# Performance work log

Hardware: AMD Instinct MI355X
Metric: run time of the kernel (lower is better)

The kernel has to match this reference:

```python
"""Hybrid bidirectional encoder trunk: DEPTH layers, each a single pre-norm mixer sub-layer.

Each layer: adaLN(c) shift/scale on RMSNorm(x) -> one combined input projection whose
columns are partitioned among four parallel token mixers (A windowed GQA with sink,
B LongNet dilated mixture, C QK-normed dense GQA with 2-D axial rotary, D 2-D
neighbourhood attention with relative bias), each with its own SiLU gate path ->
per-branch projection to D_MODEL -> per-channel sigmoid merge gates (Griffin style)
-> one output projection -> adaLN gate -> residual add. Final RMSNorm.

Inputs: x (BATCH, SEQ, D_MODEL), c (BATCH, D_MODEL); per-layer parameters stacked on a
leading DEPTH axis. Output: (BATCH, SEQ, D_MODEL).
"""
import jax, jax.numpy as jnp
from jax import lax

D_MODEL = 2048
BATCH = 2
SEQ = 8192
DEPTH = 4

HEAD_DIM = 128
ROPE_THETA = 10000.0
GRID_W = 64
BLOCK = 128
EPS = 1e-6
NEG_INF = -1e30
A_HEADS = 4
A_KV = 2
A_WINDOW = 128
B_HEADS = 4
B_KV = 4
B_PATTERNS = ((128, 1), (512, 4), (2048, 16))
C_HEADS = 4
C_KV = 2
D_HEADS = 4
D_KV = 4
NA_ROWS = 8
NA_COLS = 16

MIXER_HEADS = ((A_HEADS, A_KV), (B_HEADS, B_KV), (C_HEADS, C_KV), (D_HEADS, D_KV))
N_BRANCH = 4
BRANCH_W = A_HEADS * HEAD_DIM
IN_COLS = sum((2 * h + 2 * kv) * HEAD_DIM for h, kv in MIXER_HEADS)


def rms_norm(x, g):
    xf = x.astype(jnp.float32)
    y = xf * lax.rsqrt(jnp.mean(xf * xf, axis=-1, keepdims=True) + EPS)
    return (y * g.astype(jnp.float32)).astype(x.dtype)


def rope_tables(pos, dim):
    inv = ROPE_THETA ** (-jnp.arange(0, dim, 2, dtype=jnp.float32) / dim)
    ang = pos.astype(jnp.float32)[:, None] * inv[None, :]
    ang = jnp.concatenate([ang, ang], axis=-1)
    return (jnp.cos(ang), jnp.sin(ang))


def apply_rope(x, cos, sin):
    xf = x.astype(jnp.float32)
    x1, x2 = jnp.split(xf, 2, axis=-1)
    return (xf * cos + jnp.concatenate([-x2, x1], axis=-1) * sin).astype(x.dtype)


def apply_axial_rope(x, cos_r, sin_r, cos_c, sin_c):
    half = x.shape[-1] // 2
    return jnp.concatenate([apply_rope(x[..., :half], cos_r, sin_r),
                            apply_rope(x[..., half:], cos_c, sin_c)], axis=-1)


def column_split_points():
    points, total = [], 0
    for heads, kv in MIXER_HEADS:
        for width in (heads * HEAD_DIM, kv * HEAD_DIM, kv * HEAD_DIM, heads * HEAD_DIM):
            total += width
            points.append(total)
    return points[:-1]


def to_q_heads(t, n_kv):
    b, s, _ = t.shape
    return t.reshape(b, s, n_kv, -1, HEAD_DIM).transpose(0, 2, 3, 1, 4)


def to_kv_heads(t):
    b, s, _ = t.shape
    return t.reshape(b, s, -1, HEAD_DIM).transpose(0, 2, 1, 3)


def merge_heads(y):
    return jnp.moveaxis(y, -2, 1).reshape(y.shape[0], y.shape[-2], -1)


def banded_attention(q, k, v, reach, sink=None):
    """Bidirectional band attention |s - t| <= reach in query blocks of BLOCK.
    q: (N, Hkv, G, L, hd); k, v: (N, Hkv, L, hd). Returns out (N, Hkv, G, L, hd), lse (N, Hkv, G, L).
    sink: optional (Hkv, G) per-head logit added to every softmax denominator."""
    n, hkv, g, length, hd = q.shape
    blk = min(BLOCK, length)
    nb = -(-length // blk)
    lp = nb * blk
    qb = jnp.pad(q, ((0, 0), (0, 0), (0, 0), (0, lp - length), (0, 0))).reshape(n, hkv, g, nb, blk, hd)
    pad_kv = ((0, 0), (0, 0), (reach, lp - length + reach), (0, 0))
    kp = jnp.pad(k, pad_kv)
    vp = jnp.pad(v, pad_kv)
    span = blk + 2 * reach
    idx = jnp.arange(nb)[:, None] * blk + jnp.arange(span)[None, :]
    kband = kp[:, :, idx]
    vband = vp[:, :, idx]
    kpos = (idx - reach)[:, None, :]
    qpos = (jnp.arange(nb)[:, None] * blk + jnp.arange(blk)[None, :])[:, :, None]
    mask = (jnp.abs(qpos - kpos) <= reach) & (kpos >= 0) & (kpos < length)
    s = jnp.einsum('nhgbqd,nhbkd->nhgbqk', qb, kband).astype(jnp.float32) * (hd ** -0.5)
    s = jnp.where(mask, s, NEG_INF)
    m = jnp.max(s, axis=-1)
    if sink is not None:
        sink_b = sink.astype(jnp.float32)[None, :, :, None, None]
        m = jnp.maximum(m, sink_b)
    p = jnp.exp(s - m[..., None])
    den = jnp.sum(p, axis=-1)
    if sink is not None:
        den = den + jnp.exp(sink_b - m)
    o = jnp.einsum('nhgbqk,nhbkd->nhgbqd', p.astype(v.dtype), vband).astype(jnp.float32) / den[..., None]
    o = o.reshape(n, hkv, g, lp, hd)[:, :, :, :length].astype(q.dtype)
    lse = (m + jnp.log(den)).reshape(n, hkv, g, lp)[..., :length]
    return o, lse


def dilated_attention(q, k, v):
    """LongNet-style mixture of dilations, centred windows. q: (B, Hkv, G, S, hd).
    Pattern (window, d): keys at t + j*d, |j*d| <= window/2, gathered by stride as the
    residue-class subsequences; outputs combined with weights proportional to softmax denominators."""
    bsz, hkv, g, seq, hd = q.shape
    outs, lses = [], []
    for window, dil in B_PATTERNS:
        reach = (window // 2) // dil
        length = seq // dil
        qd = q.reshape(bsz, hkv, g, length, dil, hd).transpose(0, 4, 1, 2, 3, 5).reshape(bsz * dil, hkv, g, length, hd)
        kd = k.reshape(bsz, hkv, length, dil, hd).transpose(0, 3, 1, 2, 4).reshape(bsz * dil, hkv, length, hd)
        vd = v.reshape(bsz, hkv, length, dil, hd).transpose(0, 3, 1, 2, 4).reshape(bsz * dil, hkv, length, hd)
        o, lse = banded_attention(qd, kd, vd, reach)
        outs.append(o.reshape(bsz, dil, hkv, g, length, hd).transpose(0, 2, 3, 4, 1, 5).reshape(bsz, hkv, g, seq, hd))
        lses.append(lse.reshape(bsz, dil, hkv, g, length).transpose(0, 2, 3, 4, 1).reshape(bsz, hkv, g, seq))
    w = jax.nn.softmax(jnp.stack(lses, axis=0), axis=0)
    return jnp.sum(w[..., None] * jnp.stack(outs, axis=0).astype(jnp.float32), axis=0).astype(q.dtype)


def dense_block_attention(q, k, v):
    """Full bidirectional GQA swept over BLOCK-query blocks. q: (B, Hkv, G, S, hd); k, v: (B, Hkv, S, hd)."""
    bsz, hkv, g, seq, hd = q.shape
    nb = seq // BLOCK
    qb = jnp.moveaxis(q.reshape(bsz, hkv, g, nb, BLOCK, hd), 3, 0)

    def attend(qi):
        s = jnp.einsum('nhgqd,nhkd->nhgqk', qi, k).astype(jnp.float32) * (hd ** -0.5)
        p = jax.nn.softmax(s, axis=-1)
        return jnp.einsum('nhgqk,nhkd->nhgqd', p.astype(v.dtype), v)

    o = lax.map(attend, qb)
    return jnp.moveaxis(o, 0, 3).reshape(bsz, hkv, g, seq, hd)


def neighbourhood_attention(q, k, v, rel_bias, rows):
    """2-D neighbourhood attention on the (rows, GRID_W) grid with a kr x kc clamped window
    and learned per-head bias over the 2-D offset. q, k, v: (B, H, S, hd); rel_bias: (H, 2*NA_ROWS-1, 2*NA_COLS-1)."""
    bsz, heads, seq, hd = q.shape
    kr = min(NA_ROWS, rows)
    kc = min(NA_COLS, GRID_W)
    qg = q.reshape(bsz, heads, rows, GRID_W, hd)
    kg = k.reshape(bsz, heads, rows, GRID_W, hd)
    vg = v.reshape(bsz, heads, rows, GRID_W, hd)
    r = jnp.arange(rows)
    col = jnp.arange(GRID_W)
    row_start = jnp.clip(r - kr // 2, 0, rows - kr)
    row_idx = row_start[:, None] + jnp.arange(kr)[None, :]
    col_start = jnp.clip(col - kc // 2, 0, GRID_W - kc)
    col_mask = (col[None, :] >= col_start[:, None]) & (col[None, :] < col_start[:, None] + kc)
    kblk = kg[:, :, row_idx].reshape(bsz, heads, rows, kr * GRID_W, hd)
    vblk = vg[:, :, row_idx].reshape(bsz, heads, rows, kr * GRID_W, hd)
    dr = row_idx - r[:, None]
    dc = jnp.clip(col[None, :] - col[:, None], -(NA_COLS - 1), NA_COLS - 1)
    bias = rel_bias[:, (dr + NA_ROWS - 1)[:, None, :, None], (dc + NA_COLS - 1)[None, :, None, :]]
    bias = bias.reshape(heads, rows, GRID_W, kr * GRID_W).astype(jnp.float32)
    mask = jnp.broadcast_to(col_mask[:, None, :], (GRID_W, kr, GRID_W)).reshape(GRID_W, kr * GRID_W)
    s = jnp.einsum('bhrqd,bhrkd->bhrqk', qg, kblk).astype(jnp.float32) * (hd ** -0.5) + bias
    s = jnp.where(mask, s, NEG_INF)
    p = jax.nn.softmax(s, axis=-1)
    o = jnp.einsum('bhrqk,bhrkd->bhrqd', p.astype(v.dtype), vblk)
    return o.reshape(bsz, heads, seq, hd)


def setup_inputs(seed: int = 0) -> dict:
    key = jax.random.key(seed)
    ks = jax.random.split(key, 14)
    nrm = jax.random.normal
    f32 = jnp.float32
    return {
        "x": nrm(ks[0], (BATCH, SEQ, D_MODEL), f32),
        "c": nrm(ks[1], (BATCH, D_MODEL), f32),
        "norm_g": 1.0 + 0.02 * nrm(ks[2], (DEPTH, D_MODEL), f32),
        "w_ada": nrm(ks[3], (DEPTH, D_MODEL, 3 * D_MODEL), f32) * D_MODEL ** -0.5,
        "b_ada": 0.01 * nrm(ks[4], (DEPTH, 3 * D_MODEL), f32),
        "w_in": nrm(ks[5], (DEPTH, D_MODEL, IN_COLS), f32) * D_MODEL ** -0.5,
        "a_sink": nrm(ks[6], (DEPTH, A_HEADS), f32),
        "c_q_norm": 1.0 + 0.02 * nrm(ks[7], (DEPTH, HEAD_DIM), f32),
        "c_k_norm": 1.0 + 0.02 * nrm(ks[8], (DEPTH, HEAD_DIM), f32),
        "d_rel_bias": 0.1 * nrm(ks[9], (DEPTH, D_HEADS, 2 * NA_ROWS - 1, 2 * NA_COLS - 1), f32),
        "w_gate_merge": nrm(ks[10], (DEPTH, D_MODEL, N_BRANCH * D_MODEL), f32) * D_MODEL ** -0.5,
        "w_branch": nrm(ks[11], (DEPTH, N_BRANCH, BRANCH_W, D_MODEL), f32) * BRANCH_W ** -0.5,
        "w_out": nrm(ks[12], (DEPTH, D_MODEL, D_MODEL), f32) * D_MODEL ** -0.5,
        "final_g": 1.0 + 0.02 * nrm(ks[13], (D_MODEL,), f32),
    }


def reference(x, c, norm_g, w_ada, b_ada, w_in, a_sink, c_q_norm, c_k_norm, d_rel_bias, w_gate_merge, w_branch, w_out, final_g):
    bsz, seq, dm = x.shape
    rows = seq // GRID_W
    pos = jnp.arange(seq, dtype=jnp.int32)
    cos1, sin1 = rope_tables(pos, HEAD_DIM)
    axial = rope_tables(pos // GRID_W, HEAD_DIM // 2) + rope_tables(pos % GRID_W, HEAD_DIM // 2)
    split_points = column_split_points()
    cond = jax.nn.silu(c)
    for layer in range(DEPTH):
        shift, scale, gate = jnp.split(cond @ w_ada[layer] + b_ada[layer], 3, axis=-1)
        h = rms_norm(x, norm_g[layer]) * (1.0 + scale[:, None, :]) + shift[:, None, :]
        (qa, ka, va, ga, qb, kb, vb, gb, qc, kc, vc, gc, qd, kd, vd, gd) = jnp.split(h @ w_in[layer], split_points, axis=-1)
        ya, _ = banded_attention(apply_rope(to_q_heads(qa, A_KV), cos1, sin1),
                                 apply_rope(to_kv_heads(ka), cos1, sin1), to_kv_heads(va),
                                 A_WINDOW, a_sink[layer].reshape(A_KV, A_HEADS // A_KV))
        yb = dilated_attention(apply_rope(to_q_heads(qb, B_KV), cos1, sin1),
                               apply_rope(to_kv_heads(kb), cos1, sin1), to_kv_heads(vb))
        yc = dense_block_attention(apply_axial_rope(rms_norm(to_q_heads(qc, C_KV), c_q_norm[layer]), *axial),
                                   apply_axial_rope(rms_norm(to_kv_heads(kc), c_k_norm[layer]), *axial),
                                   to_kv_heads(vc))
        yd = neighbourhood_attention(to_kv_heads(qd), to_kv_heads(kd), to_kv_heads(vd), d_rel_bias[layer], rows)
        branches = jnp.stack([merge_heads(ya) * jax.nn.silu(ga), merge_heads(yb) * jax.nn.silu(gb),
                              merge_heads(yc) * jax.nn.silu(gc), merge_heads(yd) * jax.nn.silu(gd)], axis=2)
        proj = jnp.einsum('bsnw,nwd->bsnd', branches, w_branch[layer])
        merge_gate = jax.nn.sigmoid((h @ w_gate_merge[layer]).reshape(bsz, seq, N_BRANCH, dm))
        x = x + gate[:, None, :] * (jnp.sum(merge_gate * proj, axis=2) @ w_out[layer])
    return rms_norm(x, final_g)
```

## Files before the change

### kernel.hip

```cpp
#include <hip/hip_runtime.h>
#include <hip/hip_bf16.h>
#include <hip/hip_cooperative_groups.h>
#include <cstdio>
#include <cstdint>
#include <cmath>
namespace cg = cooperative_groups;

#define LAS __attribute__((address_space(3)))
typedef unsigned short bf16_t;
typedef short bf16x8 __attribute__((ext_vector_type(8)));
typedef short s16x4 __attribute__((ext_vector_type(4)));
typedef float f32x4 __attribute__((ext_vector_type(4)));
typedef float f32x2 __attribute__((ext_vector_type(2)));
typedef float f32x16 __attribute__((ext_vector_type(16)));
typedef unsigned u32x4 __attribute__((ext_vector_type(4)));
typedef unsigned u32x2 __attribute__((ext_vector_type(2)));

__constant__ float INV64[64] = {1.000000000e+00f, 8.659643531e-01f, 7.498942018e-01f, 6.493816376e-01f, 5.623413324e-01f, 4.869675338e-01f, 4.216965139e-01f, 3.651741147e-01f, 3.162277639e-01f, 2.738419771e-01f, 2.371373773e-01f, 2.053525001e-01f, 1.778279394e-01f, 1.539926529e-01f, 1.333521456e-01f, 1.154781953e-01f, 1.000000015e-01f, 8.659642935e-02f, 7.498942316e-02f, 6.493816525e-02f, 5.623413250e-02f, 4.869675264e-02f, 4.216964915e-02f, 3.651741147e-02f, 3.162277490e-02f, 2.738419548e-02f, 2.371373773e-02f, 2.053525113e-02f, 1.778279431e-02f, 1.539926510e-02f, 1.333521400e-02f, 1.154781971e-02f, 9.999999776e-03f, 8.659643121e-03f, 7.498942316e-03f, 6.493816152e-03f, 5.623413250e-03f, 4.869675264e-03f, 4.216964822e-03f, 3.651741194e-03f, 3.162277630e-03f, 2.738419687e-03f, 2.371373819e-03f, 2.053525066e-03f, 1.778279431e-03f, 1.539926510e-03f, 1.333521446e-03f, 1.154782018e-03f, 1.000000047e-03f, 8.659643354e-04f, 7.498941850e-04f, 6.493816036e-04f, 5.623413017e-04f, 4.869675322e-04f, 4.216965172e-04f, 3.651741135e-04f, 3.162277571e-04f, 2.738419571e-04f, 2.371373703e-04f, 2.053525095e-04f, 1.778279402e-04f, 1.539926598e-04f, 1.333521504e-04f, 1.154782003e-04f};
__constant__ float INV32[32] = {1.000000000e+00f, 7.498942018e-01f, 5.623413324e-01f, 4.216965139e-01f, 3.162277639e-01f, 2.371373773e-01f, 1.778279394e-01f, 1.333521456e-01f, 1.000000015e-01f, 7.498942316e-02f, 5.623413250e-02f, 4.216964915e-02f, 3.162277490e-02f, 2.371373773e-02f, 1.778279431e-02f, 1.333521400e-02f, 9.999999776e-03f, 7.498942316e-03f, 5.623413250e-03f, 4.216964822e-03f, 3.162277630e-03f, 2.371373819e-03f, 1.778279431e-03f, 1.333521446e-03f, 1.000000047e-03f, 7.498941850e-04f, 5.623413017e-04f, 4.216965172e-04f, 3.162277571e-04f, 2.371373703e-04f, 1.778279402e-04f, 1.333521504e-04f};

constexpr int DM = 2048, SEQ = 8192, NB = 2, NTOK = NB * SEQ, DEPTH = 4;
constexpr int INC = 7168, GMC = 8192, N1 = INC + GMC;
constexpr float EPS = 1e-6f;
constexpr int QA = 0, KA = 512, VA = 768, GA = 1024, QB_ = 1536, KB_ = 2048, VB_ = 2560, GB_ = 3072, QC = 3584, KC = 4096, VC = 4352, GC = 4608, QD = 5120, KD = 5632, VD = 6144, GD = 6656;

constexpr size_t WS_WT1 = 0;
constexpr size_t WS_WT2 = WS_WT1 + (size_t)DEPTH * N1 * DM * 2;
constexpr size_t WS_WT3 = WS_WT2 + (size_t)DEPTH * DM * DM * 2;
constexpr size_t WS_H = WS_WT3 + (size_t)DEPTH * DM * DM * 2;
constexpr size_t WS_QKVG = WS_H + (size_t)NTOK * DM * 2;
constexpr size_t WS_MG = WS_QKVG + (size_t)NTOK * INC * 2;
constexpr size_t WS_PO = WS_MG + (size_t)NTOK * GMC * 2;
constexpr size_t WS_PLSE = WS_PO + (size_t)3 * NTOK * 512 * 2;
constexpr size_t WS_ADA = WS_PLSE + (size_t)3 * NTOK * 4 * 4;
constexpr size_t WS_END = WS_ADA + (size_t)DEPTH * NB * 3 * DM * 4;

__device__ __forceinline__ unsigned cvt_pk_bf16(float lo, float hi) { unsigned r; asm volatile("v_cvt_pk_bf16_f32 %0, %1, %2" : "=v"(r) : "v"(lo), "v"(hi)); return r; }
__device__ __forceinline__ float bf_lo(unsigned w) { return __uint_as_float(w << 16); }
__device__ __forceinline__ float bf_hi(unsigned w) { return __uint_as_float(w & 0xffff0000u); }
__device__ __forceinline__ float bf2f(bf16_t v) { return __uint_as_float(((unsigned)v) << 16); }
__device__ __forceinline__ bf16_t f2bf(float f) { return (bf16_t)(cvt_pk_bf16(f, 0.f) & 0xffffu); }
__device__ __forceinline__ float sigmoidf_(float v) { return __builtin_amdgcn_rcpf(1.0f + __expf(-v)); }

namespace pg8 {
constexpr int BM = 256, BK = 64, HALF = 128, HTB = HALF * BK * 2, STAGE_BYTES = 8 * HTB, NXCD = 8, WGM = 8;
__host__ __device__ __forceinline__ int lds_byte(int r, int c) { const int st = (r >> 4) * 2 + (c >> 5), rr = r & 15, cc = c & 31, ob = rr * 64 + cc * 2; return st * 1024 + (ob ^ (((ob >> 9) & 1) << 5)); }
__host__ __device__ __forceinline__ void stage_rc(int b, int& R, int& C) { const int st = b / 1024, sb = b % 1024, swz = sb ^ (((sb >> 9) & 1) << 5); R = (st >> 1) * 16 + swz / 64; C = (st & 1) * 32 + (swz % 64) / 2; }
__host__ __device__ __forceinline__ int perm32(int rho) { const int n = rho >> 4, i = rho & 15; return 8 * (i >> 2) + 4 * n + (i & 3); }

struct Unit { int pm, pn, seg; };
struct Gemm { const bf16_t* A; const bf16_t* Bt; int ld; int kseg; };

struct Order {
    int nM, nN, nwg, G, c, segshift;
    __device__ void init(int M, int N, int G_, int c_, int segshift_) { nM = M / BM; nN = N / BM; nwg = nM * nN; G = G_; c = c_; segshift = segshift_; }
    __device__ bool next(int i, Unit& u) const {
        const long L = (long)(i >> segshift) * G + c; if (L >= nwg) return false;
        int wgid = (int)L; { const int q = nwg / NXCD, r = nwg % NXCD, xcd = wgid % NXCD, off = wgid / NXCD; wgid = (xcd < r ? xcd * (q + 1) : r * (q + 1) + (xcd - r) * q) + off; }
        const int nig = WGM * nN, gid = wgid / nig, fm = gid * WGM, gsz = (nM - fm) < WGM ? (nM - fm) : WGM;
        u.pm = fm + ((wgid % nig) % gsz); u.pn = (wgid % nig) / gsz; u.seg = i & ((1 << segshift) - 1); return true;
    }
};


struct EpiG1 {
    static constexpr bool PERM = true;
    bf16_t* qkvg; bf16_t* mg;
    __device__ __forceinline__ bool zero_after(const Unit&) const { return true; }
    __device__ __forceinline__ void operator()(f32x4 (&acc)[2][2][4][2], const Unit& u, int wr, int wc, int fr, int fq) const {
        const int row0 = u.pm * BM + wr * 64 + fr; const int pn = u.pn;
        int mode, ldc, colt; bf16_t* base;
        if (pn < 28) { base = qkvg; ldc = INC; colt = pn * BM; mode = (pn == 4 || pn == 5 || pn == 12 || pn == 13 || pn == 18 || pn == 19 || pn == 26 || pn == 27) ? 1 : 0; }
        else { base = mg; ldc = GMC; colt = (pn - 28) * BM; mode = 2; }
        const int col0 = colt + wc * 32 + 8 * fq;
#pragma unroll
        for (int ai = 0; ai < 2; ++ai)
#pragma unroll
            for (int m = 0; m < 4; ++m) { bf16_t* rowp = base + (size_t)(row0 + ai * HALF + m * 16) * ldc + col0;
#pragma unroll
                for (int bj = 0; bj < 2; ++bj) { f32x4 v0 = acc[ai][bj][m][0], v1 = acc[ai][bj][m][1];
                    if (mode != 0) {
#pragma unroll
                        for (int e = 0; e < 4; ++e) { const float s0 = sigmoidf_(v0[e]), s1 = sigmoidf_(v1[e]); v0[e] = (mode == 1) ? v0[e] * s0 : s0; v1[e] = (mode == 1) ? v1[e] * s1 : s1; }
                    }
                    u32x4 w; w.x = cvt_pk_bf16(v0[0], v0[1]); w.y = cvt_pk_bf16(v0[2], v0[3]); w.z = cvt_pk_bf16(v1[0], v1[1]); w.w = cvt_pk_bf16(v1[2], v1[3]);
                    *(u32x4*)(rowp + bj * HALF) = w; } }
    }
};
struct EpiG2 {
    static constexpr bool PERM = true;
    const bf16_t* mg; bf16_t* out;
    __device__ __forceinline__ bool zero_after(const Unit& u) const { return u.seg == 3; }
    __device__ __forceinline__ void operator()(f32x4 (&acc)[2][2][4][2], const Unit& u, int wr, int wc, int fr, int fq) const {
        const int row0 = u.pm * BM + wr * 64 + fr, col0 = u.pn * BM + wc * 32 + 8 * fq, seg = u.seg;
#pragma unroll
        for (int ai = 0; ai < 2; ++ai)
#pragma unroll
            for (int m = 0; m < 4; ++m) { const int row = row0 + ai * HALF + m * 16; const bf16_t* gp = mg + (size_t)row * GMC + seg * DM + col0;
#pragma unroll
                for (int bj = 0; bj < 2; ++bj) {
                    const u32x4 ga = *(const u32x4*)(gp + bj * HALF);
                    float f[8] = {bf_lo(ga.x), bf_hi(ga.x), bf_lo(ga.y), bf_hi(ga.y), bf_lo(ga.z), bf_hi(ga.z), bf_lo(ga.w), bf_hi(ga.w)};
                    if (seg < 3) { const u32x4 gb = *(const u32x4*)(gp + DM + bj * HALF);
                        const float d[8] = {bf_lo(gb.x), bf_hi(gb.x), bf_lo(gb.y), bf_hi(gb.y), bf_lo(gb.z), bf_hi(gb.z), bf_lo(gb.w), bf_hi(gb.w)};
#pragma unroll
                        for (int e = 0; e < 8; ++e) f[e] = f[e] * __builtin_amdgcn_rcpf(d[e]); }
                    f32x4 v0 = acc[ai][bj][m][0], v1 = acc[ai][bj][m][1];
                    v0[0] *= f[0]; v0[1] *= f[1]; v0[2] *= f[2]; v0[3] *= f[3]; v1[0] *= f[4]; v1[1] *= f[5]; v1[2] *= f[6]; v1[3] *= f[7];
                    acc[ai][bj][m][0] = v0; acc[ai][bj][m][1] = v1;
                    if (seg == 3) { u32x4 w; w.x = cvt_pk_bf16(v0[0], v0[1]); w.y = cvt_pk_bf16(v0[2], v0[3]); w.z = cvt_pk_bf16(v1[0], v1[1]); w.w = cvt_pk_bf16(v1[2], v1[3]);
                        *(u32x4*)(out + (size_t)row * DM + col0 + bj * HALF) = w; } } }
    }
};
struct EpiG3 {
    static constexpr bool PERM = false;
    const float* xin; float* xout; const float* gate;
    __device__ __forceinline__ bool zero_after(const Unit&) const { return true; }
    __device__ __forceinline__ void operator()(f32x4 (&acc)[2][2][4][2], const Unit& u, int wr, int wc, int fr, int fq) const {
        const int col0 = u.pn * BM + wc * 32 + 4 * fq;
        const float* gp = gate + (size_t)((u.pm * BM) >> 13) * (3 * DM) + col0;
        f32x4 gv[2][2];
#pragma unroll
        for (int bj = 0; bj < 2; ++bj)
// ... 268 lines not shown
  }
  SBAR(); qkt(pB0, pB1, K_lds + SHM_K, qr, r32, hi);
  finishSM(pA0, pA1, alA, l_reg, pa0, pa1, pa2, pa3); SBAR();
  pv_d0(o, vb0, pa0, pa1, pa2, pa3); mask.apply(pB0, pB1, NT - 1, wid, r32, hi); partialSM(pB0, pB1, m_reg, mnB, alB);
  __syncthreads(); RESC(alB);
  finishSM(pB0, pB1, alB, l_reg, pa0, pa1, pa2, pa3); SBAR();
  pv_d0(o, vb0 + (int)SHM_V, pa0, pa1, pa2, pa3);
  if (hi == 0) { li_l[r32] = l_reg; out.lse(wid * QBLK + r32, m_reg, l_reg); } asm volatile("s_waitcnt lgkmcnt(0)" ::: "memory");
  float rli[16];
#pragma unroll
  for (int r = 0; r < 16; ++r) rli[r] = __builtin_amdgcn_rcpf(li_l[crow(r, hi)]);
  LAS float* stg = (LAS float*)(lds + STG_OFF + wid * STG_WAVE);
#pragma unroll
  for (int half = 0; half < 2; ++half) {
#pragma unroll
    for (int r = 0; r < 16; ++r) {
      stg[crow(r, hi) * STG_STRIDE + r32] = o[half * 2][r] * rli[r]; stg[crow(r, hi) * STG_STRIDE + 32 + r32] = o[half * 2 + 1][r] * rli[r]; }
    asm volatile("s_waitcnt lgkmcnt(0)" ::: "memory");
#pragma unroll
    for (int i = 0; i < 8; ++i) { const int row = i * 4 + (lane >> 4), c4 = (lane & 15) * 4;
      const f32x4 v = *(const LAS f32x4*)(stg + row * STG_STRIDE + c4);
      out.store4(wid * QBLK + row, half * 64 + c4, v); }
    asm volatile("s_waitcnt lgkmcnt(0)" ::: "memory");
  }
#undef SLOAD
#undef SWRITE
#undef SWAIT
#undef RESC
}
}

#ifndef PH_A
#define PH_A 1
#endif
#ifndef PH_B
#define PH_B 1
#endif
#ifndef PH_C
#define PH_C 1
#endif
#ifndef PH_D
#define PH_D 1
#endif
#ifndef PH_G1
#define PH_G1 1
#endif
#ifndef PH_G2
#define PH_G2 1
#endif
#ifndef PH_G3
#define PH_G3 1
#endif

struct Params {
  const float *x, *c, *norm_g, *w_ada, *b_ada, *w_in, *a_sink, *c_q_norm, *c_k_norm, *d_rel_bias, *w_gm, *w_branch, *w_out, *final_g;
  float* out; unsigned char* ws;
};
constexpr int LDS_BYTES = 147456;

__device__ __forceinline__ float wave_sum(float v) {
#pragma unroll
  for (int o = 1; o < 64; o <<= 1) v += __shfl_xor(v, o);
  return v;
}
__device__ __forceinline__ void transpose_item(const float* __restrict__ W, int N, bf16_t* __restrict__ WT, int dpitch, int row_off, int coff, LAS float* scr, int item, int lane) {
  const int nblk = N / 32, kb = item / nblk, nb = item % nblk, k0 = 64 * kb, n0 = 32 * nb;
#pragma unroll 8
  for (int i = 0; i < 32; ++i) { const int kk = 2 * i + (lane >> 5); scr[kk * 33 + (lane & 31)] = W[(size_t)(k0 + kk) * N + n0 + (lane & 31)]; }
  asm volatile("s_waitcnt lgkmcnt(0)" ::: "memory");
  const int c = lane & 7;
#pragma unroll
  for (int j = 0; j < 4; ++j) { const int n = (lane >> 3) + 8 * j; const LAS float* s = scr + (8 * c) * 33 + n;
    u32x4 o; o.x = cvt_pk_bf16(s[0 * 33], s[1 * 33]); o.y = cvt_pk_bf16(s[2 * 33], s[3 * 33]); o.z = cvt_pk_bf16(s[4 * 33], s[5 * 33]); o.w = cvt_pk_bf16(s[6 * 33], s[7 * 33]);
    *(u32x4*)(WT + (size_t)(row_off + n0 + n) * dpitch + coff + k0 + 8 * c) = o; }
  asm volatile("s_waitcnt lgkmcnt(0)" ::: "memory");
}

__global__ void __launch_bounds__(512) mega_fwd(Params p) {
  extern __shared__ __attribute__((aligned(16))) unsigned char lds_raw[];
  LAS unsigned char* lds = (LAS unsigned char*)lds_raw;
  cg::grid_group grid = cg::this_grid();
  const int G = gridDim.x, cb = blockIdx.x, NGW = G * 8;
#define PHASE_IDS int tid = threadIdx.x; asm volatile("" : "+v"(tid)); const int lane = tid & 63, wave = __builtin_amdgcn_readfirstlane(tid >> 6), gw = cb * 8 + wave; (void)lane; (void)gw;
  unsigned char* ws = p.ws;
  bf16_t* WT1 = (bf16_t*)(ws + WS_WT1); bf16_t* WT2 = (bf16_t*)(ws + WS_WT2); bf16_t* WT3 = (bf16_t*)(ws + WS_WT3);
  bf16_t* HB = (bf16_t*)(ws + WS_H); bf16_t* YB = HB; bf16_t* QKVG = (bf16_t*)(ws + WS_QKVG); bf16_t* MERGED = QKVG; bf16_t* MG = (bf16_t*)(ws + WS_MG);
  bf16_t* PO = (bf16_t*)(ws + WS_PO); float* PLSE = (float*)(ws + WS_PLSE); float* ADA = (float*)(ws + WS_ADA);

  {
    PHASE_IDS
    LAS float* sc = (LAS float*)lds; LAS float* red = (LAS float*)(lds + 16384);
    for (int i = tid; i < NB * DM; i += 512) { const float v = p.c[i]; sc[i] = v * sigmoidf_(v); }
    __syncthreads();
    for (int u = cb; u < DEPTH * 96; u += G) {
      const int l = u / 96, jb = u % 96, col = jb * 64 + lane;
      const float* W = p.w_ada + (size_t)l * DM * (3 * DM) + col;
      float a0 = 0.f, a1 = 0.f; const int k0 = wave * 256;
#pragma unroll 8
      for (int k = 0; k < 256; ++k) { const float w = W[(size_t)(k0 + k) * (3 * DM)]; a0 += sc[k0 + k] * w; a1 += sc[DM + k0 + k] * w; }
      red[(wave * 2 + 0) * 64 + lane] = a0; red[(wave * 2 + 1) * 64 + lane] = a1;
      __syncthreads();
      if (tid < 128) { const int b = tid >> 6, cc = tid & 63; float s = 0.f;
#pragma unroll
        for (int w = 0; w < 8; ++w) s += red[(w * 2 + b) * 64 + cc];
        ADA[(size_t)(l * NB + b) * (3 * DM) + jb * 64 + cc] = s + p.b_ada[l * 3 * DM + jb * 64 + cc]; }
      __syncthreads();
    }
    __syncthreads();
    LAS float* scr = (LAS float*)(lds + wave * 16384);
    constexpr int I_IN = 32 * (INC / 32), I_GM = 32 * (GMC / 32), I_BR = 4 * 8 * 64, I_OUT = 32 * 64, I_L = I_IN + I_GM + I_BR + I_OUT;
    for (int it = gw; it < DEPTH * I_L; it += NGW) {
      const int l = it / I_L; int r = it % I_L;
      if (r < I_IN) { transpose_item(p.w_in + (size_t)l * DM * INC, INC, WT1 + (size_t)l * N1 * DM, DM, 0, 0, scr, r, lane); continue; } r -= I_IN;
      if (r < I_GM) { transpose_item(p.w_gm + (size_t)l * DM * GMC, GMC, WT1 + (size_t)l * N1 * DM, DM, INC, 0, scr, r, lane); continue; } r -= I_GM;
      if (r < I_BR) { const int n = r / 512; transpose_item(p.w_branch + (size_t)(l * 4 + n) * 512 * DM, DM, WT2 + (size_t)l * DM * DM, DM, 0, n * 512, scr, r % 512, lane); continue; } r -= I_BR;
      transpose_item(p.w_out + (size_t)l * DM * DM, DM, WT3 + (size_t)l * DM * DM, DM, 0, 0, scr, r, lane);
    }
  }
  grid.sync();

#pragma unroll 1
  for (int l = 0; l < DEPTH; ++l) {
    const float* xin = (l == 0) ? p.x : p.out;
    { PHASE_IDS
    for (int row = gw; row < NTOK; row += NGW) {
      const int b = row >> 13;
      const f32x4* xr = (const f32x4*)(xin + (size_t)row * DM) + lane;
      f32x4 v[8]; float ss = 0.f;
#pragma unroll
      for (int j = 0; j < 8; ++j) { v[j] = xr[64 * j]; ss += (v[j].x * v[j].x + v[j].y * v[j].y) + (v[j].z * v[j].z + v[j].w * v[j].w); }
      const float rstd = rsqrtf(wave_sum(ss) * (1.f / DM) + EPS);
      const float* ad = ADA + (size_t)(l * NB + b) * (3 * DM);
      u32x2* o8 = (u32x2*)(HB + (size_t)row * DM) + lane;
#pragma unroll
      for (int j = 0; j < 8; ++j) { const int col = (64 * j + lane) * 4;
        const f32x4 g = *(const f32x4*)(p.norm_g + l * DM + col), sh = *(const f32x4*)(ad + col), scl = *(const f32x4*)(ad + DM + col);
        const f32x4 y = (v[j] * rstd * g) * (scl + 1.0f) + sh;
        u32x2 w; w.x = cvt_pk_bf16(y.x, y.y); w.y = cvt_pk_bf16(y.z, y.w); o8[64 * j] = w; }
    } }
    grid.sync();
#if PH_G1
    { pg8::Gemm g{HB, WT1 + (size_t)l * N1 * DM, DM, DM}; pg8::Order S; S.init(NTOK, N1, G, cb, 0);
      pg8::EpiG1 E{QKVG, MG}; pg8::gemm_phase<pg8::EpiG1>(lds, g, S, E); }
#endif
    grid.sync();
    { PHASE_IDS
    for (int it = gw; it < NTOK * 5; it += NGW) {
      const int tok = it / 5, w5 = it % 5, s = tok & (SEQ - 1), l16 = lane & 15, hd = w5 * 4 + (lane >> 4);
      int col, type;
      if (hd < 4) { col = QA + hd * 128; type = 0; } else if (hd < 6) { col = KA + (hd - 4) * 128; type = 0; } else if (hd < 10) { col = QB_ + (hd - 6) * 128; type = 0; }
      else if (hd < 14) { col = KB_ + (hd - 10) * 128; type = 0; } else if (hd < 18) { col = QC + (hd - 14) * 128; type = 1; } else { col = KC + (hd - 18) * 128; type = 2; }
      bf16_t* base = QKVG + (size_t)tok * INC + col;
      int e0, dist; float pos; const float* inv;
      if (type == 0) { e0 = 4 * l16; dist = 64; pos = (float)s; inv = INV64 + e0; }
      else { if (l16 < 8) { e0 = 4 * l16; pos = (float)(s >> 6); inv = INV32 + e0; } else { e0 = 64 + 4 * (l16 - 8); pos = (float)(s & 63); inv = INV32 + (e0 - 64); } dist = 32; }
      const u32x2 ra = *(const u32x2*)(base + e0), rb = *(const u32x2*)(base + e0 + dist);
      float a[4] = {bf_lo(ra.x), bf_hi(ra.x), bf_lo(ra.y), bf_hi(ra.y)}, b[4] = {bf_lo(rb.x), bf_hi(rb.x), bf_lo(rb.y), bf_hi(rb.y)};
      float ss = (a[0] * a[0] + a[1] * a[1]) + (a[2] * a[2] + a[3] * a[3]) + (b[0] * b[0] + b[1] * b[1]) + (b[2] * b[2] + b[3] * b[3]);
      ss += __shfl_xor(ss, 1); ss += __shfl_xor(ss, 2); ss += __shfl_xor(ss, 4); ss += __shfl_xor(ss, 8);
      if (type != 0) { const float rstd = rsqrtf(ss * (1.f / 128.f) + EPS); const float* wn = (type == 1 ? p.c_q_norm : p.c_k_norm) + l * 128;
#pragma unroll
        for (int j = 0; j < 4; ++j) { a[j] = a[j] * rstd * wn[e0 + j]; b[j] = b[j] * rstd * wn[e0 + dist + j]; } }
      float oa[4], ob[4];
#pragma unroll
      for (int j = 0; j < 4; ++j) { const float ang = pos * inv[j]; double rev = (double)ang * 0.15915494309189535; rev -= __builtin_rint(rev);
        const float fr = (float)rev, sn = __builtin_amdgcn_sinf(fr), cs = __builtin_amdgcn_cosf(fr);
        oa[j] = a[j] * cs - b[j] * sn; ob[j] = b[j] * cs + a[j] * sn; }
      u32x2 wa, wb; wa.x = cvt_pk_bf16(oa[0], oa[1]); wa.y = cvt_pk_bf16(oa[2], oa[3]); wb.x = cvt_pk_bf16(ob[0], ob[1]); wb.y = cvt_pk_bf16(ob[2], ob[3]);
      *(u32x2*)(base + e0) = wa; *(u32x2*)(base + e0 + dist) = wb;
    } }
    grid.sync();
    { PHASE_IDS
    for (int u = cb; u < 1280; u += G) {
#if PH_A
      if (u < 256) {
        const int b = u >> 7, hq = (u >> 5) & 3, qb = u & 31, q0 = qb * 256;
        int lo = q0 - 128; if (lo < 0) lo = 0; int hi = q0 + 384; if (hi > SEQ) hi = SEQ;
        const size_t t0 = (size_t)b * SEQ + q0, k0 = (size_t)b * SEQ + lo;
        att::MaskBand mk{lo - q0, 128}; att::OutGated og{YB + t0 * DM + 0 * 512 + hq * 128, QKVG + t0 * INC + GA + hq * 128};
        att::attn_unit(QKVG + t0 * INC + QA + hq * 128, QKVG + k0 * INC + KA + (hq >> 1) * 128, QKVG + k0 * INC + VA + (hq >> 1) * 128, INC, INC, (hi - lo) >> 6,
                       p.a_sink[l * 4 + hq] * (1.0f / att::SCALE), 1.0f, mk, og, (LAS char*)lds);
      } else
#endif
#if PH_B
      if (u >= 256 && u < 1024) {
        const int v = u - 256, pt = v >> 8, b = (v >> 7) & 1, h = (v >> 5) & 3, blk = v & 31;
        const int dsh = 2 * pt, dil = 1 << dsh, L = SEQ >> dsh, bpr = L >> 8;
        const int r = blk / bpr, lb = blk % bpr, l0 = lb * 256;
        int lo = l0 - 64; if (lo < 0) lo = 0; int hi = l0 + 320; if (hi > L) hi = L;
        if (((hi - lo) >> 6) & 1) { if (lo == 0) hi += 64; else lo -= 64; }
        const size_t t0 = (size_t)b * SEQ + r + (size_t)dil * l0, k0 = (size_t)b * SEQ + r + (size_t)dil * lo;
        att::MaskBand mk{lo - l0, 64}; att::OutPartial op{PO + ((size_t)pt * NTOK + t0) * 512 + h * 128, PLSE + ((size_t)pt * NTOK + t0) * 4 + h, dil};
        att::attn_unit(QKVG + t0 * INC + QB_ + h * 128, QKVG + k0 * INC + KB_ + h * 128, QKVG + k0 * INC + VB_ + h * 128, INC * dil, INC * dil, (hi - lo) >> 6,
                       att::MFLOOR, 0.0f, mk, op, (LAS char*)lds);
      } else
#endif
#if PH_D
      if (u >= 1024) {
        const int v = u - 1024, b = v >> 7, h = (v >> 5) & 3, blk = v & 31, r0 = blk * 4;
        int lo = r0 - 4; lo = lo < 0 ? 0 : (lo > 120 ? 120 : lo); int hi = r0 + 3 - 4; hi = (hi < 0 ? 0 : (hi > 120 ? 120 : hi)) + 8;
        if ((hi - lo) & 1) { if (hi < 128) hi += 1; else lo -= 1; }
        LAS float* tab = (LAS float*)(lds + att::TAB_OFF);
        __syncthreads();
        for (int i = tid; i < 15 * 128; i += 512) { const int dr = i >> 7, dc = (i & 127) - 63;
          tab[i] = (dc >= -15 && dc <= 15) ? p.d_rel_bias[(size_t)(l * 4 + h) * 465 + dr * 31 + dc + 15] * (1.0f / att::SCALE) : 0.f; }
        __syncthreads();
        const size_t t0 = (size_t)b * SEQ + r0 * 64, k0 = (size_t)b * SEQ + lo * 64;
        att::MaskNA mk{r0, lo, tab}; att::OutGated og{YB + t0 * DM + 3 * 512 + h * 128, QKVG + t0 * INC + GD + h * 128};
        att::attn_unit<att::MaskNA, att::OutGated, 1>(QKVG + t0 * INC + QD + h * 128, QKVG + k0 * INC + KD + h * 128, QKVG + k0 * INC + VD + h * 128, INC, INC, hi - lo,
                       att::MFLOOR, 0.0f, mk, og, (LAS char*)lds);
      }
#endif
      {}
    } }
    grid.sync();
    { PHASE_IDS
    for (int tok = gw; tok < NTOK; tok += NGW) {
      const int h = lane >> 4, c8 = (lane & 15) * 8;
      const float l0 = PLSE[((size_t)0 * NTOK + tok) * 4 + h], l1 = PLSE[((size_t)1 * NTOK + tok) * 4 + h], l2 = PLSE[((size_t)2 * NTOK + tok) * 4 + h];
      const float mx = fmaxf(l0, fmaxf(l1, l2)); float w0 = __expf(l0 - mx), w1 = __expf(l1 - mx), w2 = __expf(l2 - mx); const float rs = 1.0f / (w0 + w1 + w2); w0 *= rs; w1 *= rs; w2 *= rs;
      const u32x4 o0 = *(const u32x4*)(PO + ((size_t)0 * NTOK + tok) * 512 + h * 128 + c8), o1 = *(const u32x4*)(PO + ((size_t)1 * NTOK + tok) * 512 + h * 128 + c8), o2 = *(const u32x4*)(PO + ((size_t)2 * NTOK + tok) * 512 + h * 128 + c8);
      const u32x4 gg = *(const u32x4*)(QKVG + (size_t)tok * INC + GB_ + h * 128 + c8);
      u32x4 y;
#define CMB(F) cvt_pk_bf16((w0 * bf_lo(o0.F) + w1 * bf_lo(o1.F) + w2 * bf_lo(o2.F)) * bf_lo(gg.F), (w0 * bf_hi(o0.F) + w1 * bf_hi(o1.F) + w2 * bf_hi(o2.F)) * bf_hi(gg.F))
      y.x = CMB(x); y.y = CMB(y); y.z = CMB(z); y.w = CMB(w);
#undef CMB
      *(u32x4*)(YB + (size_t)tok * DM + 1 * 512 + h * 128 + c8) = y;
    } }
#if PH_C
    for (int u = cb; u < 256; u += G) {
      const int xcd = u & 7, idx = u >> 3, pair = xcd >> 1, b = pair >> 1, kvh = pair & 1, hq = kvh * 2 + (xcd & 1), q0 = idx * 256;
      const size_t t0 = (size_t)b * SEQ + q0, k0 = (size_t)b * SEQ;
      att::MaskNone mk; att::OutGated og{YB + t0 * DM + 2 * 512 + hq * 128, QKVG + t0 * INC + GC + hq * 128};
      att::attn_unit(QKVG + t0 * INC + QC + hq * 128, QKVG + k0 * INC + KC + kvh * 128, QKVG + k0 * INC + VC + kvh * 128, INC, INC, SEQ / 64,
                     att::MFLOOR, 0.0f, mk, og, (LAS char*)lds);
    }
#endif
    grid.sync();
#if PH_G2
    { pg8::Gemm g{YB, WT2 + (size_t)l * DM * DM, DM, 512}; pg8::Order S; S.init(NTOK, DM, G, cb, 2);
      pg8::EpiG2 E{MG, MERGED}; pg8::gemm_phase<pg8::EpiG2>(lds, g, S, E); }
#endif
    grid.sync();
#if PH_G3
    { pg8::Gemm g{MERGED, WT3 + (size_t)l * DM * DM, DM, DM}; pg8::Order S; S.init(NTOK, DM, G, cb, 0);
      pg8::EpiG3 E{xin, p.out, ADA + (size_t)(l * NB) * (3 * DM) + 2 * DM}; pg8::gemm_phase<pg8::EpiG3>(lds, g, S, E); }
#endif
    grid.sync();
  }
  { PHASE_IDS
  for (int row = gw; row < NTOK; row += NGW) {
    f32x4* xr = (f32x4*)(p.out + (size_t)row * DM) + lane;
    f32x4 v[8]; float ss = 0.f;
#pragma unroll
    for (int j = 0; j < 8; ++j) { v[j] = xr[64 * j]; ss += (v[j].x * v[j].x + v[j].y * v[j].y) + (v[j].z * v[j].z + v[j].w * v[j].w); }
    const float rstd = rsqrtf(wave_sum(ss) * (1.f / DM) + EPS);
#pragma unroll
    for (int j = 0; j < 8; ++j) { const f32x4 g = *(const f32x4*)(p.final_g + (64 * j + lane) * 4); xr[64 * j] = v[j] * rstd * g; }
  } }
}

extern "C" void kernel_launch(void* const* d_in, const int* in_sizes, int n_in, void* d_out, int out_size, void* d_ws, size_t ws_size, hipStream_t stream) {
  static int grid_blocks = 0;
  if (grid_blocks == 0) {
    if (n_in != 14 || out_size != NTOK * DM || ws_size < WS_END) { fprintf(stderr, "kernel_launch: unexpected shapes (n_in %d out %d ws %zu need %zu)\n", n_in, out_size, ws_size, (size_t)WS_END); grid_blocks = -1; return; }
    int dev = 0, cus = 0, per_cu = 0;
    hipGetDevice(&dev); hipDeviceGetAttribute(&cus, hipDeviceAttributeMultiprocessorCount, dev);
    if (hipFuncSetAttribute((const void*)mega_fwd, hipFuncAttributeMaxDynamicSharedMemorySize, LDS_BYTES) != hipSuccess) { fprintf(stderr, "kernel_launch: hipFuncSetAttribute failed\n"); grid_blocks = -1; return; }
    hipOccupancyMaxActiveBlocksPerMultiprocessor(&per_cu, (const void*)mega_fwd, 512, LDS_BYTES);
    (void)hipGetLastError();
    if (per_cu < 1) per_cu = 1;
    grid_blocks = cus * 1;
  }
  if (grid_blocks < 0) return;
  Params p{};
  p.x = (const float*)d_in[0]; p.c = (const float*)d_in[1]; p.norm_g = (const float*)d_in[2]; p.w_ada = (const float*)d_in[3]; p.b_ada = (const float*)d_in[4];
  p.w_in = (const float*)d_in[5]; p.a_sink = (const float*)d_in[6]; p.c_q_norm = (const float*)d_in[7]; p.c_k_norm = (const float*)d_in[8]; p.d_rel_bias = (const float*)d_in[9];
  p.w_gm = (const float*)d_in[10]; p.w_branch = (const float*)d_in[11]; p.w_out = (const float*)d_in[12]; p.final_g = (const float*)d_in[13];
  p.out = (float*)d_out; p.ws = (unsigned char*)d_ws;
  void* args[] = {&p};
  hipError_t e = hipLaunchCooperativeKernel((const void*)mega_fwd, dim3(grid_blocks), dim3(512), args, LDS_BYTES, stream);
  if (e != hipSuccess) fprintf(stderr, "cooperative launch failed: %s (grid %d)\n", hipGetErrorString(e), grid_blocks);
}
```

Measured before the change: 8.469 ms.

## Fuse 1-D RoPE into GEMM1 epilogue via permuted weight rows; slim axial-rope pass

The rows of the input-projection weights for the A and B Q/K heads are permuted during transposition so that rotary pairs (d, d+64) land in the same accumulator lanes. GEMM1's epilogue then applies 1-D RoPE directly for those tiles and writes them out in natural order, which removes them from the separate rope pass. The standalone pass now covers only branch C's QK-norm plus axial rope, with batched loads to raise memory-level parallelism. The change also adds compile-time PROBE repeat/sync macros that are off by default, and it adds extra sin/cos work inside the GEMM epilogue.

```diff
diff --git a/kernel.hip b/kernel.hip
--- a/kernel.hip
+++ b/kernel.hip
@@ -63,12 +63,37 @@
 };
 
 
+__host__ __device__ __forceinline__ int g1_row(int n) {
+    const bool rope = (n < 768) || (n >= 1536 && n < 2560);
+    if (!rope) return n;
+    const int hb = n & ~127, d = n & 127, dd = d & 63;
+    return hb + 8 * (dd >> 2) + (dd & 3) + ((d >> 6) << 2);
+}
 struct EpiG1 {
     static constexpr bool PERM = true;
     bf16_t* qkvg; bf16_t* mg;
     __device__ __forceinline__ bool zero_after(const Unit&) const { return true; }
     __device__ __forceinline__ void operator()(f32x4 (&acc)[2][2][4][2], const Unit& u, int wr, int wc, int fr, int fq) const {
         const int row0 = u.pm * BM + wr * 64 + fr; const int pn = u.pn;
+        if (pn <= 2 || (pn >= 6 && pn <= 9)) {
+            const int g4 = (4 * wc + fq) * 4;
+            const f32x4 inv = *(const f32x4*)(INV64 + g4);
+#pragma unroll
+            for (int ai = 0; ai < 2; ++ai)
+#pragma unroll
+                for (int m = 0; m < 4; ++m) { const int row = row0 + ai * HALF + m * 16; const float pos = (float)(row & (SEQ - 1));
+                    bf16_t* rowp = qkvg + (size_t)row * INC + pn * BM + g4;
+                    f32x4 cs, sn;
+#pragma unroll
+                    for (int e = 0; e < 4; ++e) { const float ang = pos * inv[e]; double rev = (double)ang * 0.15915494309189535; rev -= __builtin_rint(rev);
+                        const float fr_ = (float)rev; sn[e] = __builtin_amdgcn_sinf(fr_); cs[e] = __builtin_amdgcn_cosf(fr_); }
+#pragma unroll
+                    for (int bj = 0; bj < 2; ++bj) { const f32x4 a = acc[ai][bj][m][0], b = acc[ai][bj][m][1];
+                        const f32x4 oa = a * cs - b * sn, ob = b * cs + a * sn;
+                        u32x2 wa, wb; wa.x = cvt_pk_bf16(oa[0], oa[1]); wa.y = cvt_pk_bf16(oa[2], oa[3]); wb.x = cvt_pk_bf16(ob[0], ob[1]); wb.y = cvt_pk_bf16(ob[2], ob[3]);
+                        *(u32x2*)(rowp + bj * HALF) = wa; *(u32x2*)(rowp + bj * HALF + 64) = wb; } }
+            return;
+        }
         int mode, ldc, colt; bf16_t* base;
         if (pn < 28) { base = qkvg; ldc = INC; colt = pn * BM; mode = (pn == 4 || pn == 5 || pn == 12 || pn == 13 || pn == 18 || pn == 19 || pn == 26 || pn == 27) ? 1 : 0; }
         else { base = mg; ldc = GMC; colt = (pn - 28) * BM; mode = 2; }
@@ -443,6 +468,12 @@
 #define PH_G3 1
 #endif
 
+#ifndef PROBE
+#define PROBE 0
+#endif
+#define REPS(k) ((PROBE == (k)) ? 2 : 1)
+#define GSYNC() do { grid.sync(); if (PROBE == 1) grid.sync(); } while (0)
+
 struct Params {
   const float *x, *c, *norm_g, *w_ada, *b_ada, *w_in, *a_sink, *c_q_norm, *c_k_norm, *d_rel_bias, *w_gm, *w_branch, *w_out, *final_g;
   float* out; unsigned char* ws;
@@ -454,6 +485,7 @@
   for (int o = 1; o < 64; o <<= 1) v += __shfl_xor(v, o);
   return v;
 }
+template <bool G1PERM>
 __device__ __forceinline__ void transpose_item(const float* __restrict__ W, int N, bf16_t* __restrict__ WT, int dpitch, int row_off, int coff, LAS float* scr, int item, int lane) {
   const int nblk = N / 32, kb = item / nblk, nb = item % nblk, k0 = 64 * kb, n0 = 32 * nb;
 #pragma unroll 8
@@ -463,7 +495,8 @@
 #pragma unroll
   for (int j = 0; j < 4; ++j) { const int n = (lane >> 3) + 8 * j; const LAS float* s = scr + (8 * c) * 33 + n;
     u32x4 o; o.x = cvt_pk_bf16(s[0 * 33], s[1 * 33]); o.y = cvt_pk_bf16(s[2 * 33], s[3 * 33]); o.z = cvt_pk_bf16(s[4 * 33], s[5 * 33]); o.w = cvt_pk_bf16(s[6 * 33], s[7 * 33]);
-    *(u32x4*)(WT + (size_t)(row_off + n0 + n) * dpitch + coff + k0 + 8 * c) = o; }
+    const int orow = G1PERM ? pg8::g1_row(n0 + n) : (n0 + n);
+    *(u32x4*)(WT + (size_t)(row_off + orow) * dpitch + coff + k0 + 8 * c) = o; }
   asm volatile("s_waitcnt lgkmcnt(0)" ::: "memory");
 }
 
@@ -478,8 +511,9 @@
   bf16_t* HB = (bf16_t*)(ws + WS_H); bf16_t* YB = HB; bf16_t* QKVG = (bf16_t*)(ws + WS_QKVG); bf16_t* MERGED = QKVG; bf16_t* MG = (bf16_t*)(ws + WS_MG);
   bf16_t* PO = (bf16_t*)(ws + WS_PO); float* PLSE = (float*)(ws + WS_PLSE); float* ADA = (float*)(ws + WS_ADA);
 
-  {
+  for (int rep = 0; rep < REPS(4); ++rep) {
     PHASE_IDS
+    __syncthreads();
     LAS float* sc = (LAS float*)lds; LAS float* red = (LAS float*)(lds + 16384);
     for (int i = tid; i < NB * DM; i += 512) { const float v = p.c[i]; sc[i] = v * sigmoidf_(v); }
     __syncthreads();
@@ -502,18 +536,18 @@
     constexpr int I_IN = 32 * (INC / 32), I_GM = 32 * (GMC / 32), I_BR = 4 * 8 * 64, I_OUT = 32 * 64, I_L = I_IN + I_GM + I_BR + I_OUT;
     for (int it = gw; it < DEPTH * I_L; it += NGW) {
       const int l = it / I_L; int r = it % I_L;
-      if (r < I_IN) { transpose_item(p.w_in + (size_t)l * DM * INC, INC, WT1 + (size_t)l * N1 * DM, DM, 0, 0, scr, r, lane); continue; } r -= I_IN;
-      if (r < I_GM) { transpose_item(p.w_gm + (size_t)l * DM * GMC, GMC, WT1 + (size_t)l * N1 * DM, DM, INC, 0, scr, r, lane); continue; } r -= I_GM;
-      if (r < I_BR) { const int n = r / 512; transpose_item(p.w_branch + (size_t)(l * 4 + n) * 512 * DM, DM, WT2 + (size_t)l * DM * DM, DM, 0, n * 512, scr, r % 512, lane); continue; } r -= I_BR;
-      transpose_item(p.w_out + (size_t)l * DM * DM, DM, WT3 + (size_t)l * DM * DM, DM, 0, 0, scr, r, lane);
+      if (r < I_IN) { transpose_item<true>(p.w_in + (size_t)l * DM * INC, INC, WT1 + (size_t)l * N1 * DM, DM, 0, 0, scr, r, lane); continue; } r -= I_IN;
+      if (r < I_GM) { transpose_item<false>(p.w_gm + (size_t)l * DM * GMC, GMC, WT1 + (size_t)l * N1 * DM, DM, INC, 0, scr, r, lane); continue; } r -= I_GM;
+      if (r < I_BR) { const int n = r / 512; transpose_item<false>(p.w_branch + (size_t)(l * 4 + n) * 512 * DM, DM, WT2 + (size_t)l * DM * DM, DM, 0, n * 512, scr, r % 512, lane); continue; } r -= I_BR;
+      transpose_item<false>(p.w_out + (size_t)l * DM * DM, DM, WT3 + (size_t)l * DM * DM, DM, 0, 0, scr, r, lane);
     }
   }
-  grid.sync();
+  GSYNC();
 
 #pragma unroll 1
   for (int l = 0; l < DEPTH; ++l) {
     const float* xin = (l == 0) ? p.x : p.out;
-    { PHASE_IDS
+    for (int rep = 0; rep < REPS(4); ++rep) { PHASE_IDS
     for (int row = gw; row < NTOK; row += NGW) {
       const int b = row >> 13;
       const f32x4* xr = (const f32x4*)(xin + (size_t)row * DM) + lane;
@@ -529,39 +563,41 @@
         const f32x4 y = (v[j] * rstd * g) * (scl + 1.0f) + sh;
         u32x2 w; w.x = cvt_pk_bf16(y.x, y.y); w.y = cvt_pk_bf16(y.z, y.w); o8[64 * j] = w; }
     } }
-    grid.sync();
+    GSYNC();
 #if PH_G1
-    { pg8::Gemm g{HB, WT1 + (size_t)l * N1 * DM, DM, DM}; pg8::Order S; S.init(NTOK, N1, G, cb, 0);
+    for (int rep = 0; rep < REPS(2); ++rep) { pg8::Gemm g{HB, WT1 + (size_t)l * N1 * DM, DM, DM}; pg8::Order S; S.init(NTOK, N1, G, cb, 0);
       pg8::EpiG1 E{QKVG, MG}; pg8::gemm_phase<pg8::EpiG1>(lds, g, S, E); }
 #endif
-    grid.sync();
-    { PHASE_IDS
-    for (int it = gw; it < NTOK * 5; it += NGW) {
-      const int tok = it / 5, w5 = it % 5, s = tok & (SEQ - 1), l16 = lane & 15, hd = w5 * 4 + (lane >> 4);
-      int col, type;
-      if (hd < 4) { col = QA + hd * 128; type = 0; } else if (hd < 6) { col = KA + (hd - 4) * 128; type = 0; } else if (hd < 10) { col = QB_ + (hd - 6) * 128; type = 0; }
-      else if (hd < 14) { col = KB_ + (hd - 10) * 128; type = 0; } else if (hd < 18) { col = QC + (hd - 14) * 128; type = 1; } else { col = KC + (hd - 18) * 128; type = 2; }
-      bf16_t* base = QKVG + (size_t)tok * INC + col;
-      int e0, dist; float pos; const float* inv;
-      if (type == 0) { e0 = 4 * l16; dist = 64; pos = (float)s; inv = INV64 + e0; }
-      else { if (l16 < 8) { e0 = 4 * l16; pos = (float)(s >> 6); inv = INV32 + e0; } else { e0 = 64 + 4 * (l16 - 8); pos = (float)(s & 63); inv = INV32 + (e0 - 64); } dist = 32; }
-      const u32x2 ra = *(const u32x2*)(base + e0), rb = *(const u32x2*)(base + e0 + dist);
-      float a[4] = {bf_lo(ra.x), bf_hi(ra.x), bf_lo(ra.y), bf_hi(ra.y)}, b[4] = {bf_lo(rb.x), bf_hi(rb.x), bf_lo(rb.y), bf_hi(rb.y)};
-      float ss = (a[0] * a[0] + a[1] * a[1]) + (a[2] * a[2] + a[3] * a[3]) + (b[0] * b[0] + b[1] * b[1]) + (b[2] * b[2] + b[3] * b[3]);
-      ss += __shfl_xor(ss, 1); ss += __shfl_xor(ss, 2); ss += __shfl_xor(ss, 4); ss += __shfl_xor(ss, 8);
-      if (type != 0) { const float rstd = rsqrtf(ss * (1.f / 128.f) + EPS); const float* wn = (type == 1 ? p.c_q_norm : p.c_k_norm) + l * 128;
-#pragma unroll
-        for (int j = 0; j < 4; ++j) { a[j] = a[j] * rstd * wn[e0 + j]; b[j] = b[j] * rstd * wn[e0 + dist + j]; } }
-      float oa[4], ob[4];
-#pragma unroll
-      for (int j = 0; j < 4; ++j) { const float ang = pos * inv[j]; double rev = (double)ang * 0.15915494309189535; rev -= __builtin_rint(rev);
-        const float fr = (float)rev, sn = __builtin_amdgcn_sinf(fr), cs = __builtin_amdgcn_cosf(fr);
-        oa[j] = a[j] * cs - b[j] * sn; ob[j] = b[j] * cs + a[j] * sn; }
-      u32x2 wa, wb; wa.x = cvt_pk_bf16(oa[0], oa[1]); wa.y = cvt_pk_bf16(oa[2], oa[3]); wb.x = cvt_pk_bf16(ob[0], ob[1]); wb.y = cvt_pk_bf16(ob[2], ob[3]);
-      *(u32x2*)(base + e0) = wa; *(u32x2*)(base + e0 + dist) = wb;
-    } }
-    grid.sync();
-    { PHASE_IDS
+    GSYNC();
+    for (int rep = 0; rep < REPS(3); ++rep) { PHASE_IDS
+    for (int it0 = gw; it0 < NTOK * 2; it0 += 4 * NGW) {
+      const int l16 = lane & 15, sub = lane >> 4;
+      int e0; const float* inv;
+      if (l16 < 8) { e0 = 4 * l16; inv = INV32 + e0; } else { e0 = 64 + 4 * (l16 - 8); inv = INV32 + (e0 - 64); }
+      const f32x4 iv = *(const f32x4*)inv;
+      u32x2 ra[4], rb[4]; bf16_t* bp[4]; bool act[4];
+#pragma unroll
+      for (int k = 0; k < 4; ++k) { const int it = it0 + k * NGW; const int tok = it >> 1, isk = it & 1;
+        act[k] = (it < NTOK * 2) && (isk == 0 || sub < 2);
+        bp[k] = QKVG + (size_t)(act[k] ? tok : 0) * INC + (isk ? KC : QC) + (act[k] ? sub : 0) * 128 + e0;
+        ra[k] = *(const u32x2*)bp[k]; rb[k] = *(const u32x2*)(bp[k] + 32); }
+#pragma unroll
+      for (int k = 0; k < 4; ++k) { const int it = it0 + k * NGW; const int tok = it >> 1, isk = it & 1, s = tok & (SEQ - 1);
+        const float pos = (l16 < 8) ? (float)(s >> 6) : (float)(s & 63);
+        float a[4] = {bf_lo(ra[k].x), bf_hi(ra[k].x), bf_lo(ra[k].y), bf_hi(ra[k].y)}, b[4] = {bf_lo(rb[k].x), bf_hi(rb[k].x), bf_lo(rb[k].y), bf_hi(rb[k].y)};
+        float ss = (a[0] * a[0] + a[1] * a[1]) + (a[2] * a[2] + a[3] * a[3]) + (b[0] * b[0] + b[1] * b[1]) + (b[2] * b[2] + b[3] * b[3]);
+        ss += __shfl_xor(ss, 1); ss += __shfl_xor(ss, 2); ss += __shfl_xor(ss, 4); ss += __shfl_xor(ss, 8);
+        const float rstd = rsqrtf(ss * (1.f / 128.f) + EPS); const float* wn = (isk ? p.c_k_norm : p.c_q_norm) + l * 128 + e0;
+        const f32x4 wa_ = *(const f32x4*)wn, wb_ = *(const f32x4*)(wn + 32);
+        float oa[4], ob[4];
+#pragma unroll
+        for (int j = 0; j < 4; ++j) { const float av = a[j] * rstd * wa_[j], bv = b[j] * rstd * wb_[j];
+          const float ang = pos * iv[j]; double rev = (double)ang * 0.15915494309189535; rev -= __builtin_rint(rev);
+          const float fr = (float)rev, sn = __builtin_amdgcn_sinf(fr), cs = __builtin_amdgcn_cosf(fr);
+          oa[j] = av * cs - bv * sn; ob[j] = bv * cs + av * sn; }
+        u32x2 wa, wb; wa.x = cvt_pk_bf16(oa[0], oa[1]); wa.y = cvt_pk_bf16(oa[2], oa[3]); wb.x = cvt_pk_bf16(ob[0], ob[1]); wb.y = cvt_pk_bf16(ob[2], ob[3]);
+        if (act[k]) { *(u32x2*)bp[k] = wa; *(u32x2*)(bp[k] + 32) = wb; } }
+    }
     for (int u = cb; u < 1280; u += G) {
 #if PH_A
       if (u < 256) {
@@ -604,8 +640,8 @@
 #endif
       {}
     } }
-    grid.sync();
-    { PHASE_IDS
+    GSYNC();
+    for (int rep = 0; rep < REPS(4); ++rep) { PHASE_IDS
     for (int tok = gw; tok < NTOK; tok += NGW) {
       const int h = lane >> 4, c8 = (lane & 15) * 8;
       const float l0 = PLSE[((size_t)0 * NTOK + tok) * 4 + h], l1 = PLSE[((size_t)1 * NTOK + tok) * 4 + h], l2 = PLSE[((size_t)2 * NTOK + tok) * 4 + h];
@@ -619,6 +655,7 @@
       *(u32x4*)(YB + (size_t)tok * DM + 1 * 512 + h * 128 + c8) = y;
     } }
 #if PH_C
+    for (int rep = 0; rep < REPS(3) * REPS(6); ++rep)
     for (int u = cb; u < 256; u += G) {
       const int xcd = u & 7, idx = u >> 3, pair = xcd >> 1, b = pair >> 1, kvh = pair & 1, hq = kvh * 2 + (xcd & 1), q0 = idx * 256;
       const size_t t0 = (size_t)b * SEQ + q0, k0 = (size_t)b * SEQ;
@@ -627,17 +664,17 @@
                      att::MFLOOR, 0.0f, mk, og, (LAS char*)lds);
     }
 #endif
-    grid.sync();
+    GSYNC();
 #if PH_G2
-    { pg8::Gemm g{YB, WT2 + (size_t)l * DM * DM, DM, 512}; pg8::Order S; S.init(NTOK, DM, G, cb, 2);
+    for (int rep = 0; rep < REPS(5); ++rep) { pg8::Gemm g{YB, WT2 + (size_t)l * DM * DM, DM, 512}; pg8::Order S; S.init(NTOK, DM, G, cb, 2);
       pg8::EpiG2 E{MG, MERGED}; pg8::gemm_phase<pg8::EpiG2>(lds, g, S, E); }
 #endif
-    grid.sync();
+    GSYNC();
 #if PH_G3
-    { pg8::Gemm g{MERGED, WT3 + (size_t)l * DM * DM, DM, DM}; pg8::Order S; S.init(NTOK, DM, G, cb, 0);
-      pg8::EpiG3 E{xin, p.out, ADA + (size_t)(l * NB) * (3 * DM) + 2 * DM}; pg8::gemm_phase<pg8::EpiG3>(lds, g, S, E); }
-#endif
-    grid.sync();
+    for (int rep = 0; rep < REPS(7); ++rep) { pg8::Gemm g{MERGED, WT3 + (size_t)l * DM * DM, DM, DM}; pg8::Order S; S.init(NTOK, DM, G, cb, 0);
+      pg8::EpiG3 E{xin, (PROBE == 7 && rep == 0) ? (float*)MG : p.out, ADA + (size_t)(l * NB) * (3 * DM) + 2 * DM}; pg8::gemm_phase<pg8::EpiG3>(lds, g, S, E); }
+#endif
+    GSYNC();
   }
   { PHASE_IDS
   for (int row = gw; row < NTOK; row += NGW) {
```

After: 8.097 ms. 4.4% less time.
